# Optimization experiments

Measured on AMD Instinct MI355X. Metric: run time of the kernel, lower is better.

The kernel has to match this reference:

```python
"""Hybrid bidirectional encoder trunk (DEPTH layers), run on two request groups with shared weights.

Each layer: h = RMSNorm(x); one combined input projection of h is partitioned into three parallel
head groups: (A) a multi-scale centred pooling mixer (4 channel groups, windows 2/4/8/16),
(B) bidirectional grouped-query self-attention with per-head RMS-normalised q/k and 2-D axial rotary
positions on a GRID_W-wide token grid, swept in 128-query blocks, and (C) 4-head cross-attention into
256 memory tokens. Every group has its own SiLU gate path from the same projection. Gated group outputs
are concatenated, passed through one output projection, RMS-normalised (sandwich norm) and added to x.

Inputs:  x_prompt (BATCH, SEQ, D_MODEL), x_sample (DEC_BATCH, DEC_SEQ, D_MODEL),
         mem_prompt (BATCH, 256, D_MODEL), mem_sample (DEC_BATCH, 256, D_MODEL), per-layer stacked weights.
Outputs: (y_prompt (BATCH, SEQ, D_MODEL), y_sample (DEC_BATCH, DEC_SEQ, D_MODEL)).
"""
import jax, jax.numpy as jnp
from jax import lax
import numpy as np

D_MODEL = 1024
BATCH = 16
SEQ = 2048
DEPTH = 2
DEC_BATCH = 4
DEC_SEQ = 4096

GRID_W = 64
N_MEM = 256
HEAD_DIM = 64
N_HEADS = 8
N_KV_HEADS = 2
ATTN_W = N_HEADS * HEAD_DIM
KV_W = N_KV_HEADS * HEAD_DIM
POOL_W = 256
POOL_WINDOWS = (2, 4, 8, 16)
POOL_GROUP = POOL_W // len(POOL_WINDOWS)
N_XHEADS = 4
XATTN_W = N_XHEADS * HEAD_DIM
MIX_W = POOL_W + ATTN_W + XATTN_W
IN_W = 2 * POOL_W + 2 * ATTN_W + 2 * KV_W + 2 * XATTN_W
Q_BLOCK = 128
ROPE_THETA = 10000.0
ROPE_PAIRS = HEAD_DIM // 4
EPS = 1e-6


def rms_norm(x, g):
    xf = x.astype(jnp.float32)
    y = xf * lax.rsqrt(jnp.mean(xf * xf, axis=-1, keepdims=True) + EPS)
    return (y * g.astype(jnp.float32)).astype(x.dtype)


def axial_rope(T):
    rows = T // GRID_W
    row = jnp.repeat(jnp.arange(rows), GRID_W).astype(jnp.float32)
    col = jnp.tile(jnp.arange(GRID_W), rows).astype(jnp.float32)
    freqs = ROPE_THETA ** (-jnp.arange(ROPE_PAIRS, dtype=jnp.float32) / ROPE_PAIRS)
    ang = jnp.stack([row[:, None] * freqs, col[:, None] * freqs], axis=1)
    return jnp.cos(ang), jnp.sin(ang)


def apply_rope(x, cos, sin):
    B, T, H, D = x.shape
    xr = x.astype(jnp.float32).reshape(B, T, H, 2, 2, ROPE_PAIRS)
    a, b = xr[..., 0, :], xr[..., 1, :]
    c, s = cos[None, :, None], sin[None, :, None]
    out = jnp.stack([a * c - b * s, b * c + a * s], axis=-2)
    return out.reshape(B, T, H, D).astype(x.dtype)


def multiscale_pool(u, pool_w, pool_scale):
    B, T, _ = u.shape
    uf = u.astype(jnp.float32)
    cs = jnp.concatenate([jnp.zeros((B, 1, POOL_W), jnp.float32), jnp.cumsum(uf, axis=1)], axis=1)
    t = jnp.arange(T)
    outs = []
    for g, w in enumerate(POOL_WINDOWS):
        lo = jnp.clip(t - w // 2, 0, T)
        hi = jnp.clip(t + w - w // 2, 0, T)
        sl = slice(g * POOL_GROUP, (g + 1) * POOL_GROUP)
        csg = cs[:, :, sl]
        cnt = (hi - lo).astype(jnp.float32)[None, :, None]
        mean = (jnp.take(csg, hi, axis=1) - jnp.take(csg, lo, axis=1)) / cnt
        d = (mean - uf[:, :, sl]).astype(u.dtype)
        outs.append(jnp.einsum('btc,cd->btd', d, pool_w[g]))
    return jnp.concatenate(outs, axis=-1) * pool_scale


def block_self_attention(q, k, v):
    B, T, H, D = q.shape
    G = H // N_KV_HEADS
    nb = T // Q_BLOCK
    qb = q.reshape(B, nb, Q_BLOCK, N_KV_HEADS, G, D).transpose(1, 0, 2, 3, 4, 5)
    scale = D ** -0.5

    def one_block(qblk):
        s = jnp.einsum('bqkgd,bskd->bkgqs', qblk, k, preferred_element_type=jnp.float32) * scale
        p = jax.nn.softmax(s, axis=-1)
        return jnp.einsum('bkgqs,bskd->bqkgd', p.astype(v.dtype), v)

    o = lax.map(one_block, qb)
    return o.transpose(1, 0, 2, 3, 4, 5).reshape(B, T, H * D)


def memory_attention(q, k, v):
    B, T, XH, D = q.shape
    s = jnp.einsum('bthd,bmhd->bhtm', q, k, preferred_element_type=jnp.float32) * (D ** -0.5)
    p = jax.nn.softmax(s, axis=-1)
    return jnp.einsum('bhtm,bmhd->bthd', p.astype(v.dtype), v).reshape(B, T, XH * D)


SPLITS = [int(i) for i in np.cumsum([POOL_W, POOL_W, ATTN_W, KV_W, KV_W, ATTN_W, XATTN_W])]


def hybrid_layer(x, mem, cos, sin, norm_pre, norm_post, w_in, pool_w, pool_scale,
                 q_norm, k_norm, mem_norm, w_mem_kv, w_out):
    B, T, _ = x.shape
    h = rms_norm(x, norm_pre)
    z = jnp.einsum('btd,de->bte', h, w_in)
    u_pool, g_pool, q, k, v, g_attn, q_x, g_x = jnp.split(z, SPLITS, axis=-1)

    pool_out = multiscale_pool(u_pool, pool_w, pool_scale) * jax.nn.silu(g_pool)

    q = apply_rope(rms_norm(q.reshape(B, T, N_HEADS, HEAD_DIM), q_norm), cos, sin)
    k = apply_rope(rms_norm(k.reshape(B, T, N_KV_HEADS, HEAD_DIM), k_norm), cos, sin)
    v = v.reshape(B, T, N_KV_HEADS, HEAD_DIM)
    attn_out = block_self_attention(q, k, v) * jax.nn.silu(g_attn)

    mh = rms_norm(mem, mem_norm)
    kv_m = jnp.einsum('bmd,de->bme', mh, w_mem_kv)
    k_m, v_m = jnp.split(kv_m, [XATTN_W], axis=-1)
    M = mem.shape[1]
    x_out = memory_attention(q_x.reshape(B, T, N_XHEADS, HEAD_DIM),
                             k_m.reshape(B, M, N_XHEADS, HEAD_DIM),
                             v_m.reshape(B, M, N_XHEADS, HEAD_DIM)) * jax.nn.silu(g_x)

    mix = jnp.concatenate([pool_out, attn_out, x_out], axis=-1)
    y = jnp.einsum('bte,ed->btd', mix, w_out)
    return x + rms_norm(y, norm_post)


def run_trunk(x, mem, norm_pre, norm_post, w_in, pool_w, pool_scale,
              q_norm, k_norm, mem_norm, w_mem_kv, w_out):
    cos, sin = axial_rope(x.shape[1])
    for l in range(DEPTH):
        x = hybrid_layer(x, mem, cos, sin, norm_pre[l], norm_post[l], w_in[l], pool_w[l], pool_scale[l],
                         q_norm[l], k_norm[l], mem_norm[l], w_mem_kv[l], w_out[l])
    return x


def setup_inputs(seed: int = 0) -> dict:
    key = jax.random.key(seed)
    ks = jax.random.split(key, 16)
    f32 = jnp.float32

    def gain(k, shape):
        return 1.0 + 0.02 * jax.random.normal(k, shape, f32)

    return {
        "x_prompt": jax.random.normal(ks[0], (BATCH, SEQ, D_MODEL), f32),
        "x_sample": jax.random.normal(ks[1], (DEC_BATCH, DEC_SEQ, D_MODEL), f32),
        "mem_prompt": jax.random.normal(ks[2], (BATCH, N_MEM, D_MODEL), f32),
        "mem_sample": jax.random.normal(ks[3], (DEC_BATCH, N_MEM, D_MODEL), f32),
        "norm_pre": gain(ks[4], (DEPTH, D_MODEL)),
        "norm_post": gain(ks[5], (DEPTH, D_MODEL)),
        "w_in": jax.random.normal(ks[6], (DEPTH, D_MODEL, IN_W), f32) * D_MODEL ** -0.5,
        "pool_w": jax.random.normal(ks[7], (DEPTH, len(POOL_WINDOWS), POOL_GROUP, POOL_GROUP), f32) * POOL_GROUP ** -0.5,
        "pool_scale": 1.0 + 0.1 * jax.random.normal(ks[8], (DEPTH, POOL_W), f32),
        "q_norm": gain(ks[9], (DEPTH, HEAD_DIM)),
        "k_norm": gain(ks[10], (DEPTH, HEAD_DIM)),
        "mem_norm": gain(ks[11], (DEPTH, D_MODEL)),
        "w_mem_kv": jax.random.normal(ks[12], (DEPTH, D_MODEL, 2 * XATTN_W), f32) * D_MODEL ** -0.5,
        "w_out": jax.random.normal(ks[13], (DEPTH, MIX_W, D_MODEL), f32) * MIX_W ** -0.5,
    }


def reference(x_prompt, x_sample, mem_prompt, mem_sample, norm_pre, norm_post, w_in, pool_w, pool_scale,
              q_norm, k_norm, mem_norm, w_mem_kv, w_out):
    y_prompt = run_trunk(x_prompt, mem_prompt, norm_pre, norm_post, w_in, pool_w, pool_scale,
                         q_norm, k_norm, mem_norm, w_mem_kv, w_out)
    y_sample = run_trunk(x_sample, mem_sample, norm_pre, norm_post, w_in, pool_w, pool_scale,
                         q_norm, k_norm, mem_norm, w_mem_kv, w_out)
    return (y_prompt, y_sample)
```

## Files before the change

kernel.hip:

```cpp
#include <hip/hip_runtime.h>
#include <hip/hip_cooperative_groups.h>
#include <stdint.h>
#include <cstdio>
namespace cg = cooperative_groups;

typedef unsigned short bf16_t;
typedef short bf16x8 __attribute__((ext_vector_type(8)));
typedef float f32x4 __attribute__((ext_vector_type(4)));
typedef float f32x16 __attribute__((ext_vector_type(16)));
typedef unsigned u32x4 __attribute__((ext_vector_type(4)));
typedef unsigned u32x2 __attribute__((ext_vector_type(2)));
typedef __bf16 bf16x2_t __attribute__((ext_vector_type(2)));
typedef float f32x2_t __attribute__((ext_vector_type(2)));
#define DI __device__ __forceinline__

constexpr int NTOK = 49152;
constexpr int NPROMPT = 32768;
constexpr int DM = 1024;
constexpr int INW = 2304;
constexpr int NMEMTOK = 5120;
constexpr int DEPTH = 2;
constexpr float EPS = 1e-6f;
constexpr float L2E = 1.4426950408889634f;

// ... 34 lines not shown
    v += __shfl_xor(v, 1); v += __shfl_xor(v, 2); v += __shfl_xor(v, 4);
    v += __shfl_xor(v, 8); v += __shfl_xor(v, 16); v += __shfl_xor(v, 32);
    return v;
}
DI float xhalf_max(float v) {
    auto r = __builtin_amdgcn_permlane32_swap(__float_as_uint(v), __float_as_uint(v), false, false);
    return fmaxf(__uint_as_float(r[0]), __uint_as_float(r[1]));
}
DI float silu_f(float x) { return x * __builtin_amdgcn_rcpf(1.0f + __builtin_amdgcn_exp2f(-x * L2E)); }
DI f32x4 mfma16(bf16x8 a, bf16x8 b, f32x4 c) { return __builtin_amdgcn_mfma_f32_16x16x32_bf16(a, b, c, 0, 0, 0); }
DI f32x16 mfma32(bf16x8 a, bf16x8 b, f32x16 c) { return __builtin_amdgcn_mfma_f32_32x32x16_bf16(a, b, c, 0, 0, 0); }

DI void transpose_tile(const float* __restrict__ src, int ldn, bf16_t* __restrict__ dst, int ldk, int k0, int n0, unsigned char* smem) {
    float* tile = (float*)smem;
    const int tid = opaque_tid();
    __syncthreads();
#pragma unroll
    for (int i = 0; i < 2; ++i) {
        const int id = tid + 512 * i, r = id >> 4, c4 = id & 15;
        const f32x4 v = *(const f32x4*)(src + (size_t)(k0 + r) * ldn + n0 + c4 * 4);
        tile[r * 65 + c4 * 4 + 0] = v[0]; tile[r * 65 + c4 * 4 + 1] = v[1]; tile[r * 65 + c4 * 4 + 2] = v[2]; tile[r * 65 + c4 * 4 + 3] = v[3];
    }
    __syncthreads();
    {
        const int n = tid >> 3, kc = tid & 7;
        float v[8];
#pragma unroll
        for (int j = 0; j < 8; ++j) v[j] = tile[(kc * 8 + j) * 65 + n];
        u32x4 o; o.x = pk_bf16(v[0], v[1]); o.y = pk_bf16(v[2], v[3]); o.z = pk_bf16(v[4], v[5]); o.w = pk_bf16(v[6], v[7]);
        *(u32x4*)(dst + (size_t)(n0 + n) * ldk + k0 + kc * 8) = o;
    }
}

DI void rms_row_f32(const float* __restrict__ src, const float* __restrict__ g, bf16_t* __restrict__ dst, int lane) {
    f32x4 v[4]; float ss = 0.f;
#pragma unroll
    for (int j = 0; j < 4; ++j) { v[j] = *(const f32x4*)(src + j * 256 + lane * 4); ss += v[j][0] * v[j][0] + v[j][1] * v[j][1] + v[j][2] * v[j][2] + v[j][3] * v[j][3]; }
    ss = wave_sum(ss);
    const float r = rsqrtf(ss * (1.0f / 1024.0f) + EPS);
#pragma unroll
    for (int j = 0; j < 4; ++j) {
        const f32x4 gg = *(const f32x4*)(g + j * 256 + lane * 4);
        u32x2 o; o.x = pk_bf16(v[j][0] * r * gg[0], v[j][1] * r * gg[1]); o.y = pk_bf16(v[j][2] * r * gg[2], v[j][3] * r * gg[3]);
        *(u32x2*)(dst + j * 256 + lane * 4) = o;
    }
}

DI void rope_entry(int idx, float* table) {
    const int n = idx >> 4, pp = idx & 15;
    double fd = 1.0;
    for (int i = 0; i < pp; ++i) fd *= 0.5623413251903491;
    const float f = (float)fd;
    const float a = (float)n * f;
    double r = (double)a;
    const double k = rint(r * 0.15915494309189535);
    r -= k * 6.283185307179586;
    const double r2 = r * r;
    double sn = r, cs = 1.0, ts = r, tc = 1.0;
    for (int i = 1; i <= 16; ++i) {
        tc = -tc * r2 / (double)((2 * i - 1) * (2 * i));
        ts = -ts * r2 / (double)((2 * i) * (2 * i + 1));
        cs += tc; sn += ts;
    }
    table[idx * 2] = (float)cs; table[idx * 2 + 1] = (float)sn;
}

struct EpiArgs {
    bf16_t* C;
    bf16_t* VT;
    const float* qn; const float* kn; const float* rope;
// ... 71 lines not shown
#pragma unroll
            for (int fi = 0; fi < 4; ++fi) {
                u32x2 o; o.x = pk_bf16(acc[fi][ti][0], acc[fi][ti][1]); o.y = pk_bf16(acc[fi][ti][2], acc[fi][ti][3]);
                *(u32x2*)(rowp + fi * 16) = o;
            }
        }
    } else if (MODE == 2) {
        if (cb < 256) {
#pragma unroll
            for (int ti = 0; ti < TI; ++ti) {
                bf16_t* rowp = e.C + (size_t)(tokb + ti * 16) * 256 + cb + 4 * q4;
#pragma unroll
                for (int fi = 0; fi < 4; ++fi) {
                    u32x2 o; o.x = pk_bf16(acc[fi][ti][0], acc[fi][ti][1]); o.y = pk_bf16(acc[fi][ti][2], acc[fi][ti][3]);
                    *(u32x2*)(rowp + fi * 16) = o;
                }
            }
        } else {
            const int hx = (cb - 256) >> 6;
#pragma unroll
            for (int ti = 0; ti < TI; ++ti) {
                const int mt = tokb + ti * 16, b = mt >> 8, m = mt & 255;
                bf16_t* bp = e.VT + ((size_t)(b * 4 + hx) * 64) * 256 + m;
#pragma unroll
                for (int fi = 0; fi < 4; ++fi)
#pragma unroll
                    for (int i = 0; i < 4; ++i) bp[(size_t)(fi * 16 + 4 * q4 + i) * 256] = (bf16_t)(pk_bf16(acc[fi][ti][i], 0.f) & 0xffffu);
            }
        }
    } else {
        if (cb >= 512 && cb < 1152) {
            const bool isq = cb < 1024;
            const float* gn = isq ? e.qn : e.kn;
            const float osc = isq ? 0.125f : 1.0f;
            f32x4 g[4];
#pragma unroll
            for (int fi = 0; fi < 4; ++fi) g[fi] = *(const f32x4*)(gn + fi * 16 + 4 * q4);
#pragma unroll
            for (int ti = 0; ti < TI; ++ti) {
                const int tok = tokb + ti * 16;
                float ss = 0.f;
#pragma unroll
                for (int fi = 0; fi < 4; ++fi)
#pragma unroll
                    for (int i = 0; i < 4; ++i) ss += acc[fi][ti][i] * acc[fi][ti][i];
                ss += __shfl_xor(ss, 16); ss += __shfl_xor(ss, 32);
                const float rinv = rsqrtf(ss * (1.0f / 64.0f) + EPS);
                const int t = (tok < NPROMPT) ? (tok & 2047) : (tok & 4095);
                const int rowi = t >> 6, coli = t & 63;
                const f32x4* rt = (const f32x4*)(e.rope + (rowi * 16 + 4 * q4) * 2);
                const f32x4* ct = (const f32x4*)(e.rope + (coli * 16 + 4 * q4) * 2);
                const f32x4 r01 = rt[0], r23 = rt[1], c01 = ct[0], c23 = ct[1];
                const float rc[4] = {r01[0], r01[2], r23[0], r23[2]}, rs[4] = {r01[1], r01[3], r23[1], r23[3]};
                const float cc[4] = {c01[0], c01[2], c23[0], c23[2]}, cs[4] = {c01[1], c01[3], c23[1], c23[3]};
                float o[4][4];
#pragma unroll
                for (int i = 0; i < 4; ++i) {
                    const float a0 = acc[0][ti][i] * rinv * g[0][i], b0 = acc[1][ti][i] * rinv * g[1][i];
                    const float a1 = acc[2][ti][i] * rinv * g[2][i], b1 = acc[3][ti][i] * rinv * g[3][i];
                    o[0][i] = (a0 * rc[i] - b0 * rs[i]) * osc; o[1][i] = (b0 * rc[i] + a0 * rs[i]) * osc;
                    o[2][i] = (a1 * cc[i] - b1 * cs[i]) * osc; o[3][i] = (b1 * cc[i] + a1 * cs[i]) * osc;
                }
                bf16_t* rowp = e.C + (size_t)tok * INW + cb + 4 * q4;
#pragma unroll
                for (int fi = 0; fi < 4; ++fi) {
                    u32x2 w; w.x = pk_bf16(o[fi][0], o[fi][1]); w.y = pk_bf16(o[fi][2], o[fi][3]);
                    *(u32x2*)(rowp + fi * 16) = w;
                }
            }
        } else if (cb >= 1152 && cb < 1280) {
            const int kvh = (cb - 1152) >> 6;
#pragma unroll
            for (int ti = 0; ti < TI; ++ti) {
                const int tok = tokb + ti * 16;
                bf16_t* bp; size_t T;
                if (tok < NPROMPT) { const int b = tok >> 11, t = tok & 2047; T = 2048; bp = e.VT + ((size_t)(b * 2 + kvh) * 64) * 2048 + t; }
                else { const int b = (tok - NPROMPT) >> 12, t = tok & 4095; T = 4096; bp = e.VT + (size_t)NPROMPT * 128 + ((size_t)(b * 2 + kvh) * 64) * 4096 + t; }
#pragma unroll
                for (int fi = 0; fi < 4; ++fi)
#pragma unroll
                    for (int i = 0; i < 4; ++i) bp[(size_t)(fi * 16 + 4 * q4 + i) * T] = (bf16_t)(pk_bf16(acc[fi][ti][i], 0.f) & 0xffffu);
            }
        } else {
            const int kind = (cb < 256) ? 0 : ((cb >= 1792 && cb < 2048) ? 2 : 1);
#pragma unroll
            for (int ti = 0; ti < TI; ++ti) {
                bf16_t* rowp = e.C + (size_t)(tokb + ti * 16) * INW + cb + 4 * q4;
#pragma unroll
                for (int fi = 0; fi < 4; ++fi) {
                    float v[4];
#pragma unroll
                    for (int i = 0; i < 4; ++i) { const float x = acc[fi][ti][i]; v[i] = (kind == 0) ? x : ((kind == 2) ? x * 0.125f : silu_f(x)); }
                    u32x2 o; o.x = pk_bf16(v[0], v[1]); o.y = pk_bf16(v[2], v[3]);
                    *(u32x2*)(rowp + fi * 16) = o;
                }
            }
        }
    }
}

#define SB_() __builtin_amdgcn_sched_barrier(0)
#define KFRAG(KS, KB) (*(const bf16x8*)(kp + (KB) * 4096 + k_off + ((((KS) * 2 + h) ^ kswz) << 4)))
#define VFRAG(KK, DB) (*(const bf16x8*)(vp + (DB) * 4096 + v_off + ((((KK) * 2 + h) ^ vswz) << 4)))
#define EXP4(S, I0) { _Pragma("unroll") for (int i_ = (I0); i_ < (I0) + 4; ++i_) { S[i_] = __builtin_amdgcn_exp2f(S[i_] * L2E - mb); rs += S[i_]; } }
#define EXP4F(S, I0) { f32x2_t a_ = {S[(I0)], S[(I0) + 1]}, b_ = {S[(I0) + 2], S[(I0) + 3]}; \
        a_ = a_ * (f32x2_t){L2E, L2E} - (f32x2_t){mb, mb}; b_ = b_ * (f32x2_t){L2E, L2E} - (f32x2_t){mb, mb}; \
        S[(I0)] = __builtin_amdgcn_exp2f(a_.x); S[(I0) + 1] = __builtin_amdgcn_exp2f(a_.y); S[(I0) + 2] = __builtin_amdgcn_exp2f(b_.x); S[(I0) + 3] = __builtin_amdgcn_exp2f(b_.y); \
        rs2 += (f32x2_t){S[(I0)], S[(I0) + 1]} + (f32x2_t){S[(I0) + 2], S[(I0) + 3]}; }
#define EXPQ(S, I0) { if (FIXM) EXP4F(S, I0) else EXP4(S, I0) }
#define PACK8(S, I0) ({ u32x4 t_; t_.x = pk_bf16(S[(I0)], S[(I0) + 1]); t_.y = pk_bf16(S[(I0) + 2], S[(I0) + 3]); t_.z = pk_bf16(S[(I0) + 4], S[(I0) + 5]); t_.w = pk_bf16(S[(I0) + 6], S[(I0) + 7]); __builtin_bit_cast(bf16x8, t_); })
DI float max8(const f32x16& s, int i0, float mx) {
    mx = fmaxf(fmaxf(mx, s[i0]), s[i0 + 1]); mx = fmaxf(fmaxf(mx, s[i0 + 2]), s[i0 + 3]);
    mx = fmaxf(fmaxf(mx, s[i0 + 4]), s[i0 + 5]); mx = fmaxf(fmaxf(mx, s[i0 + 6]), s[i0 + 7]);
    return mx;
}
#define EXP2F(S, I0) { S[(I0)] = __builtin_amdgcn_exp2f(S[(I0)] * L2E - mb); S[(I0) + 1] = __builtin_amdgcn_exp2f(S[(I0) + 1] * L2E - mb); rs += S[(I0)] + S[(I0) + 1]; \
        asm volatile("" : "+v"(S[(I0)]), "+v"(S[(I0) + 1]), "+v"(rs)); }
#define PIN1(X) asm volatile("" : "+v"(X))
template <bool DO_PV, bool DO_QK>
DI void attn_step_fix(f32x16& s0, f32x16& s1, f32x16& n0, f32x16& n1, const bf16x8 (&pp)[4], bf16x8 (&pc)[4],
                      f32x16& o0, f32x16& o1, const float m, float& lsum, const bf16x8 (&qf)[4],
                      const unsigned char* kp, const unsigned char* vp, int k_off, int kswz, int v_off, int vswz, int h) {
    bf16x8 va0, vb0, va1, vb1, va2, vb2, va3, vb3, ka0, kb0, ka1, kb1, ka2, kb2, ka3, kb3;
    const float mb = m * L2E;
    float rs = 0.f;
    if (DO_PV) { va0 = VFRAG(0, 0); vb0 = VFRAG(0, 1); va1 = VFRAG(1, 0); vb1 = VFRAG(1, 1); }
    EXP2F(s0, 0);  if (DO_PV) { o0 = mfma32(va0, pp[0], o0); va2 = VFRAG(2, 0); vb2 = VFRAG(2, 1); } SB_();
    EXP2F(s0, 2);  if (DO_PV) { o1 = mfma32(vb0, pp[0], o1); va3 = VFRAG(3, 0); vb3 = VFRAG(3, 1); } SB_();
    EXP2F(s0, 4);  if (DO_PV) { o0 = mfma32(va1, pp[1], o0); } if (DO_QK) { ka0 = KFRAG(0, 0); kb0 = KFRAG(0, 1); } SB_();
    EXP2F(s0, 6);  if (DO_PV) { o1 = mfma32(vb1, pp[1], o1); } if (DO_QK) { ka1 = KFRAG(1, 0); kb1 = KFRAG(1, 1); } SB_();
    EXP2F(s0, 8);  if (DO_PV) { o0 = mfma32(va2, pp[2], o0); } SB_();
    EXP2F(s0, 10); if (DO_PV) { o1 = mfma32(vb2, pp[2], o1); } pc[0] = PACK8(s0, 0); PIN1(pc[0]); SB_();
    EXP2F(s0, 12); if (DO_PV) { o0 = mfma32(va3, pp[3], o0); } SB_();
    EXP2F(s0, 14); if (DO_PV) { o1 = mfma32(vb3, pp[3], o1); } SB_();
    EXP2F(s1, 0);  if (DO_QK) { n0 = mfma32(ka0, qf[0], (f32x16){0.f, 0.f, 0.f, 0.f, 0.f, 0.f, 0.f, 0.f, 0.f, 0.f, 0.f, 0.f, 0.f, 0.f, 0.f, 0.f}); ka2 = KFRAG(2, 0); kb2 = KFRAG(2, 1); } pc[1] = PACK8(s0, 8); PIN1(pc[1]); SB_();
    EXP2F(s1, 2);  if (DO_QK) { n1 = mfma32(kb0, qf[0], (f32x16){0.f, 0.f, 0.f, 0.f, 0.f, 0.f, 0.f, 0.f, 0.f, 0.f, 0.f, 0.f, 0.f, 0.f, 0.f, 0.f}); ka3 = KFRAG(3, 0); kb3 = KFRAG(3, 1); } SB_();
    EXP2F(s1, 4);  if (DO_QK) { n0 = mfma32(ka1, qf[1], n0); } SB_();
    EXP2F(s1, 6);  if (DO_QK) { n1 = mfma32(kb1, qf[1], n1); } SB_();
    EXP2F(s1, 8);  if (DO_QK) { n0 = mfma32(ka2, qf[2], n0); } pc[2] = PACK8(s1, 0); PIN1(pc[2]); SB_();
    EXP2F(s1, 10); if (DO_QK) { n1 = mfma32(kb2, qf[2], n1); } SB_();
    EXP2F(s1, 12); if (DO_QK) { n0 = mfma32(ka3, qf[3], n0); } SB_();
    EXP2F(s1, 14); if (DO_QK) { n1 = mfma32(kb3, qf[3], n1); } pc[3] = PACK8(s1, 8); PIN1(pc[3]);
    lsum += rs;
    SB_();
}
template <bool DO_PV, bool DO_QK, bool FIXM>
DI void attn_step(f32x16& s0, f32x16& s1, f32x16& n0, f32x16& n1, const bf16x8 (&pp)[4], bf16x8 (&pc)[4],
                  f32x16& o0, f32x16& o1, float& m, float& lsum, const bf16x8 (&qf)[4],
                  const unsigned char* kp, const unsigned char* vp, int k_off, int kswz, int v_off, int vswz, int h) {
    if (FIXM) { attn_step_fix<DO_PV, DO_QK>(s0, s1, n0, n1, pp, pc, o0, o1, m, lsum, qf, kp, vp, k_off, kswz, v_off, vswz, h); return; }
    bf16x8 va0, vb0, va1, vb1, va2, vb2, va3, vb3, ka0, kb0, ka1, kb1, ka2, kb2, ka3, kb3;
    if (DO_PV) { va0 = VFRAG(0, 0); vb0 = VFRAG(0, 1); va1 = VFRAG(1, 0); vb1 = VFRAG(1, 1); }
    float mx = s0[0];
    if (DO_PV) o0 = mfma32(va0, pp[0], o0);
    if (!FIXM) mx = max8(s0, 0, mx);
    SB_();
    if (DO_PV) { o1 = mfma32(vb0, pp[0], o1); va2 = VFRAG(2, 0); vb2 = VFRAG(2, 1); }
    if (!FIXM) mx = max8(s0, 8, mx);
    SB_();
    if (DO_PV) { o0 = mfma32(va1, pp[1], o0); va3 = VFRAG(3, 0); vb3 = VFRAG(3, 1); }
    if (!FIXM) mx = max8(s1, 0, mx);
    SB_();
    if (DO_PV) o1 = mfma32(vb1, pp[1], o1);
    bool need = false; float alpha = 1.0f;
    if (!FIXM) {
        mx = max8(s1, 8, mx);
        mx = xhalf_max(mx);
        need = mx > m + 5.5f;
        const float mnew = need ? mx : m;
        alpha = __builtin_amdgcn_exp2f((m - mnew) * L2E);
        m = mnew;
    }
    const float mb = m * L2E;
    float rs = 0.f; f32x2_t rs2 = {0.f, 0.f};
    SB_();
    if (DO_PV) o0 = mfma32(va2, pp[2], o0);
    if (DO_QK) { ka0 = KFRAG(0, 0); kb0 = KFRAG(0, 1); }
    EXPQ(s0, 0);
    SB_();
    if (DO_PV) o1 = mfma32(vb2, pp[2], o1);
    if (DO_QK) { ka1 = KFRAG(1, 0); kb1 = KFRAG(1, 1); }
    EXPQ(s0, 4);
    SB_();
    if (DO_PV) o0 = mfma32(va3, pp[3], o0);
    EXPQ(s0, 8);
    SB_();
    if (DO_PV) o1 = mfma32(vb3, pp[3], o1);
    EXPQ(s0, 12);
    SB_();
    if (DO_QK) { n0 = mfma32(ka0, qf[0], (f32x16){0.f, 0.f, 0.f, 0.f, 0.f, 0.f, 0.f, 0.f, 0.f, 0.f, 0.f, 0.f, 0.f, 0.f, 0.f, 0.f}); ka2 = KFRAG(2, 0); kb2 = KFRAG(2, 1); }
    EXPQ(s1, 0);
    SB_();
    if (DO_QK) { n1 = mfma32(kb0, qf[0], (f32x16){0.f, 0.f, 0.f, 0.f, 0.f, 0.f, 0.f, 0.f, 0.f, 0.f, 0.f, 0.f, 0.f, 0.f, 0.f, 0.f}); ka3 = KFRAG(3, 0); kb3 = KFRAG(3, 1); }
    EXPQ(s1, 4);
    SB_();
    if (DO_QK) n0 = mfma32(ka1, qf[1], n0);
    EXPQ(s1, 8);
    SB_();
    if (DO_QK) n1 = mfma32(kb1, qf[1], n1);
    EXPQ(s1, 12);
    SB_();
    if (DO_QK) n0 = mfma32(ka2, qf[2], n0);
    pc[0] = PACK8(s0, 0);
    SB_();
    if (DO_QK) n1 = mfma32(kb2, qf[2], n1);
    pc[1] = PACK8(s0, 8);
// ... 122 lines not shown
    {
        u32x4 kk[4], vv[4];
#pragma unroll
        for (int i = 0; i < 4; ++i) { kk[i] = *(const u32x4*)(K + (size_t)(lrow + 64 * i) * 256 + lc * 8); vv[i] = *(const u32x4*)(VT + (size_t)lrow * 256 + (i * 8 + lc) * 8); }
        __syncthreads();
#pragma unroll
        for (int i = 0; i < 4; ++i) { *(u32x4*)(smem + i * 16384 + st_off) = kk[i]; *(u32x4*)(smem + i * 16384 + 8192 + st_off) = vv[i]; }
    }
    const bf16_t* gp = G + (size_t)(wave * 32 + r) * INW + 4 * h;
    u32x2 gga[4], ggb[4];
#pragma unroll
    for (int gq = 0; gq < 4; ++gq) { gga[gq] = *(const u32x2*)(gp + 8 * gq); ggb[gq] = *(const u32x2*)(gp + 32 + 8 * gq); }
    __syncthreads();
    const int pr = (r & ~12) | ((r & 4) << 1) | ((r & 8) >> 1);
    const int kswz = (pr >> 1) & 7, vswz = (r >> 1) & 7;
    const int k_off = pr * 128, v_off = r * 128;
    f32x16 o0, o1;
#pragma unroll
    for (int i = 0; i < 16; ++i) { o0[i] = 0.f; o1[i] = 0.f; }
    float m = -1e30f, lsum = 0.f;
#pragma unroll 1
    for (int kt = 0; kt < 4; ++kt) {
        const unsigned char* kp = smem + kt * 16384;
        const unsigned char* vp = kp + 8192;
        f32x16 s0, s1;
        s0 = mfma32(KFRAG(0, 0), qf[0], (f32x16){0.f, 0.f, 0.f, 0.f, 0.f, 0.f, 0.f, 0.f, 0.f, 0.f, 0.f, 0.f, 0.f, 0.f, 0.f, 0.f});
        s1 = mfma32(KFRAG(0, 1), qf[0], (f32x16){0.f, 0.f, 0.f, 0.f, 0.f, 0.f, 0.f, 0.f, 0.f, 0.f, 0.f, 0.f, 0.f, 0.f, 0.f, 0.f});
#pragma unroll
        for (int ks = 1; ks < 4; ++ks) { s0 = mfma32(KFRAG(ks, 0), qf[ks], s0); s1 = mfma32(KFRAG(ks, 1), qf[ks], s1); }
        float mx = s0[0];
        mx = max8(s0, 0, mx); mx = max8(s0, 8, mx); mx = max8(s1, 0, mx); mx = max8(s1, 8, mx);
        mx = xhalf_max(mx);
        const float mnew = fmaxf(m, mx);
        const float alpha = __builtin_amdgcn_exp2f((m - mnew) * L2E);
        m = mnew;
        const float mb = mnew * L2E;
        float rs = 0.f;
#pragma unroll
        for (int i = 0; i < 16; ++i) { s0[i] = __builtin_amdgcn_exp2f(s0[i] * L2E - mb); s1[i] = __builtin_amdgcn_exp2f(s1[i] * L2E - mb); rs += s0[i] + s1[i]; }
        lsum = lsum * alpha + rs;
#pragma unroll
        for (int i = 0; i < 16; ++i) { o0[i] *= alpha; o1[i] *= alpha; }
        bf16x8 pf[4];
        pf[0] = PACK8(s0, 0); pf[1] = PACK8(s0, 8); pf[2] = PACK8(s1, 0); pf[3] = PACK8(s1, 8);
#pragma unroll
        for (int kk2 = 0; kk2 < 4; ++kk2) { o0 = mfma32(VFRAG(kk2, 0), pf[kk2], o0); o1 = mfma32(VFRAG(kk2, 1), pf[kk2], o1); }
    }
    const float lt = lsum + __shfl_xor(lsum, 32);
    const float inv = 1.0f / lt;
    bf16_t* op = O + (size_t)(wave * 32 + r) * 1024 + 4 * h;
#pragma unroll
    for (int gq = 0; gq < 4; ++gq) {
        {
            const u32x2 gg = gga[gq];
            u32x2 w;
            w.x = pk_bf16(o0[4 * gq] * inv * bflo(gg.x), o0[4 * gq + 1] * inv * bfhi(gg.x));
            w.y = pk_bf16(o0[4 * gq + 2] * inv * bflo(gg.y), o0[4 * gq + 3] * inv * bfhi(gg.y));
            *(u32x2*)(op + 8 * gq) = w;
        }
        {
            const u32x2 gg = ggb[gq];
            u32x2 w;
            w.x = pk_bf16(o1[4 * gq] * inv * bflo(gg.x), o1[4 * gq + 1] * inv * bfhi(gg.x));
            w.y = pk_bf16(o1[4 * gq + 2] * inv * bflo(gg.y), o1[4 * gq + 3] * inv * bfhi(gg.y));
            *(u32x2*)(op + 32 + 8 * gq) = w;
        }
    }
}

DI void pool_item(const bf16_t* __restrict__ Z, const bf16_t* __restrict__ PWT, const float* __restrict__ pscale, bf16_t* __restrict__ MIX,
                  int tokg0, unsigned char* smem) {
    const int tid = opaque_tid(), lane = tid & 63, wave = tid >> 6;
// ... 48 lines not shown
                o.w = pk_bf16(s[6] * icnt - bflo(c.w), s[7] * icnt - bfhi(c.w));
                df[t2][ks] = __builtin_bit_cast(bf16x8, o);
            }
        f32x4 acc[4][2];
#pragma unroll
        for (int i = 0; i < 4; ++i)
#pragma unroll
            for (int j = 0; j < 2; ++j) acc[i][j] = (f32x4){0.f, 0.f, 0.f, 0.f};
#pragma unroll
        for (int fi = 0; fi < 4; ++fi)
#pragma unroll
            for (int ks = 0; ks < 2; ++ks) {
                const bf16x8 wf = wfr[fi][ks];
#pragma unroll
                for (int t2 = 0; t2 < 2; ++t2) acc[fi][t2] = mfma16(wf, df[t2][ks], acc[fi][t2]);
            }
#pragma unroll
        for (int t2 = 0; t2 < 2; ++t2) {
            const size_t tok = (size_t)tokg0 + (th * 2 + t2) * 16 + r16;
#pragma unroll
            for (int fi = 0; fi < 4; ++fi) {
                const int n = g * 64 + fi * 16 + 4 * q4;
                const f32x4 ps = psr[fi];
                const u32x2 gg = ggr[t2][fi];
                u32x2 w;
                w.x = pk_bf16(acc[fi][t2][0] * ps[0] * bflo(gg.x), acc[fi][t2][1] * ps[1] * bfhi(gg.x));
                w.y = pk_bf16(acc[fi][t2][2] * ps[2] * bflo(gg.y), acc[fi][t2][3] * ps[3] * bfhi(gg.y));
                *(u32x2*)(MIX + tok * 1024 + n) = w;
            }
        }
    }
}

DI void post_row(const float* __restrict__ xsrc, bf16_t* __restrict__ yh, const float* __restrict__ gpost, const float* __restrict__ gpre_next,
                 float* __restrict__ xdst, bool last, int lane) {
    u32x4 yv[2]; f32x4 xv[4];
#pragma unroll
    for (int j = 0; j < 2; ++j) yv[j] = *(const u32x4*)(yh + j * 512 + lane * 8);
#pragma unroll
    for (int j = 0; j < 2; ++j) { xv[2 * j] = *(const f32x4*)(xsrc + j * 512 + lane * 8); xv[2 * j + 1] = *(const f32x4*)(xsrc + j * 512 + lane * 8 + 4); }
    float y[16];
#pragma unroll
    for (int j = 0; j < 2; ++j) {
        y[8 * j + 0] = bflo(yv[j].x); y[8 * j + 1] = bfhi(yv[j].x); y[8 * j + 2] = bflo(yv[j].y); y[8 * j + 3] = bfhi(yv[j].y);
        y[8 * j + 4] = bflo(yv[j].z); y[8 * j + 5] = bfhi(yv[j].z); y[8 * j + 6] = bflo(yv[j].w); y[8 * j + 7] = bfhi(yv[j].w);
    }
    float ss = 0.f;
#pragma unroll
    for (int i = 0; i < 16; ++i) ss += y[i] * y[i];
    ss = wave_sum(ss);
    const float r = rsqrtf(ss * (1.0f / 1024.0f) + EPS);
    float xn[16]; float ss2 = 0.f;
#pragma unroll
    for (int j = 0; j < 2; ++j) {
        const f32x4 g0 = *(const f32x4*)(gpost + j * 512 + lane * 8), g1 = *(const f32x4*)(gpost + j * 512 + lane * 8 + 4);
#pragma unroll
        for (int i = 0; i < 4; ++i) {
            xn[8 * j + i] = xv[2 * j][i] + y[8 * j + i] * r * g0[i];
            xn[8 * j + 4 + i] = xv[2 * j + 1][i] + y[8 * j + 4 + i] * r * g1[i];
        }
    }
#pragma unroll
    for (int i = 0; i < 16; ++i) ss2 += xn[i] * xn[i];
#pragma unroll
    for (int j = 0; j < 2; ++j) {
        *(f32x4*)(xdst + j * 512 + lane * 8) = (f32x4){xn[8 * j], xn[8 * j + 1], xn[8 * j + 2], xn[8 * j + 3]};
        *(f32x4*)(xdst + j * 512 + lane * 8 + 4) = (f32x4){xn[8 * j + 4], xn[8 * j + 5], xn[8 * j + 6], xn[8 * j + 7]};
    }
    if (!last) {
        ss2 = wave_sum(ss2);
        const float r2 = rsqrtf(ss2 * (1.0f / 1024.0f) + EPS);
#pragma unroll
        for (int j = 0; j < 2; ++j) {
// ... 76 lines not shown
    cg::grid_group grid = cg::this_grid();
    const int nb = gridDim.x, bid = blockIdx.x;
    if (threadIdx.x == 0) xb_words = make_uint4(0u, 0u, 0u, 0u);
    __syncthreads();
    XcdBarrier xb = xcd_barrier_post((unsigned*)(p.ws + OFF_BAR), (volatile LAS unsigned*)&xb_words);
    if (p.phase_end > 1000) grid.sync();
    for (int ph = p.phase_begin; ph < p.phase_end; ++ph) {
        const int tid = opaque_tid(), lane = tid & 63, wave = tid >> 6;
        unsigned char* ws = p.ws;
        bf16_t* H = (bf16_t*)(ws + OFF_H);
        bf16_t* Z = (bf16_t*)(ws + OFF_Z);
        bf16_t* VT = (bf16_t*)(ws + OFF_VT);
        bf16_t* MIX = (bf16_t*)(ws + OFF_MIX);
        bf16_t* WIN = (bf16_t*)(ws + OFF_WIN);
        bf16_t* WOUT = (bf16_t*)(ws + OFF_WOUT);
        bf16_t* WMEM = (bf16_t*)(ws + OFF_WMEM);
        bf16_t* PW = (bf16_t*)(ws + OFF_PW);
        bf16_t* MH = (bf16_t*)(ws + OFF_MH);
        bf16_t* KM = (bf16_t*)(ws + OFF_KM);
        bf16_t* VMT = (bf16_t*)(ws + OFF_VMT);
        float* ROPE = (float*)(ws + OFF_ROPE);
        if (ph == 0) {
            for (int i = bid; i < 1928; i += nb) {
                if (i < 1152) { const int l = i / 576, j = i % 576, kt = j / 36, ntile = j % 36;
                    transpose_tile(p.w_in + (size_t)l * DM * INW, INW, WIN + (size_t)l * INW * DM, DM, kt * 64, ntile * 64, smem);
                } else if (i < 1664) { const int ii = i - 1152, l = ii / 256, j = ii % 256, kt = j / 16, ntile = j % 16;
                    transpose_tile(p.w_out + (size_t)l * DM * DM, DM, WOUT + (size_t)l * DM * DM, DM, kt * 64, ntile * 64, smem);
                } else if (i < 1920) { const int ii = i - 1664, l = ii / 128, j = ii % 128, kt = j / 8, ntile = j % 8;
                    transpose_tile(p.w_mem_kv + (size_t)l * DM * 512, 512, WMEM + (size_t)l * 512 * DM, DM, kt * 64, ntile * 64, smem);
                } else { const int ii = i - 1920;
                    transpose_tile(p.pool_w + (size_t)ii * 4096, 64, PW + (size_t)ii * 4096, 64, 0, 0, smem);
                }
            }
            for (int i = bid * 8 + wave; i < NTOK + 2 * NMEMTOK; i += nb * 8) {
                if (i < NTOK) {
                    const float* src = (i < NPROMPT) ? p.x_prompt + (size_t)i * DM : p.x_sample + (size_t)(i - NPROMPT) * DM;
                    rms_row_f32(src, p.norm_pre, H + (size_t)i * DM, lane);
                } else {
                    const int ii = i - NTOK, l = ii / NMEMTOK, mt = ii % NMEMTOK;
                    const float* src = (mt < 4096) ? p.mem_prompt + (size_t)mt * DM : p.mem_sample + (size_t)(mt - 4096) * DM;
                    rms_row_f32(src, p.mem_norm + l * DM, MH + ((size_t)l * NMEMTOK + mt) * DM, lane);
                }
            }
            for (int i = bid * 512 + tid; i < 1024; i += nb * 512) rope_entry(i, ROPE);
        } else {
            const int l = (ph - 1) >> 2, sub = (ph - 1) & 3;
            if (sub == 0) {
                EpiArgs e; e.C = Z; e.VT = VT; e.qn = p.q_norm + l * 64; e.kn = p.k_norm + l * 64; e.rope = ROPE;
                const bf16_t* Wl = WIN + (size_t)l * INW * DM;
                EpiArgs e2; e2.C = KM + (size_t)l * NMEMTOK * 256; e2.VT = VMT + (size_t)l * NMEMTOK * 256; e2.qn = nullptr; e2.kn = nullptr; e2.rope = nullptr;
                const bf16_t* Wm = WMEM + (size_t)l * 512 * DM;
                const bf16_t* Am = MH + (size_t)l * NMEMTOK * DM;
                for (int i = bid; i < 1728 + 40; i += nb) {
                    if (i < 1728) {
                        const int j = i >> 3, mg = j / 72, rem = j % 72;
                        const int mt = (i & 7) * 24 + mg * 8 + (rem & 7), ntile = rem >> 3;
                        gemm_tile<0>(H, Wl, mt * 256, ntile * 256, e, smem);
                    } else {
                        const int j = i - 1728;
                        gemm_tile<2>(Am, Wm, (j >> 1) * 256, (j & 1) * 256, e2, smem);
                    }
                }
            } else if (sub == 1) {
                float gq = fabsf(p.q_norm[l * 64 + lane]), gk = fabsf(p.k_norm[l * 64 + lane]);
#pragma unroll
                for (int o = 1; o < 64; o <<= 1) { gq = fmaxf(gq, __shfl_xor(gq, o)); gk = fmaxf(gk, __shfl_xor(gk, o)); }
                const float mfix = 8.0f * gq * gk * 1.02f;
                const bool fixm = mfix < 20.0f;
                for (int i = bid; i < 3072; i += nb) {
                    if (i < 1536) {
                        int b, kvh, j, T; size_t tok0, vtb;
                        if (i < 512) { const int R = i >> 8, ip = i & 255, grp = ip & 7; j = R * 32 + (ip >> 3); b = grp >> 1; kvh = grp & 1; T = 4096;
                            tok0 = (size_t)NPROMPT + (size_t)b * 4096; vtb = (size_t)NPROMPT * 128 + ((size_t)(b * 2 + kvh) * 64) * 4096; }
                        else { const int ii = i - 512, R = ii >> 8, ip = ii & 255, grp = R * 8 + (ip & 7); j = ip >> 3; b = grp >> 1; kvh = grp & 1; T = 2048;
                            tok0 = (size_t)b * 2048; vtb = ((size_t)(b * 2 + kvh) * 64) * 2048; }
                        const int qblk = j >> 2, head = kvh * 4 + (j & 3);
                        const size_t q0 = tok0 + (size_t)qblk * 256;
                        if (fixm) attn_item<true>(Z + q0 * INW + 512 + head * 64, INW, Z + tok0 * INW + 1024 + kvh * 64, INW, VT + vtb, T, T,
                                  MIX + q0 * 1024 + 256 + head * 64, Z + q0 * INW + 1280 + head * 64, smem, mfix);
                        else attn_item<false>(Z + q0 * INW + 512 + head * 64, INW, Z + tok0 * INW + 1024 + kvh * 64, INW, VT + vtb, T, T,
                                  MIX + q0 * 1024 + 256 + head * 64, Z + q0 * INW + 1280 + head * 64, smem, 0.f);
                    } else if (i < 2304) {
                        const int ii = i - 1536, qb = ii >> 2, hx = ii & 3;
                        const size_t q0 = (size_t)qb * 256;
                        const int b = (q0 < NPROMPT) ? (int)(q0 >> 11) : 16 + (int)((q0 - NPROMPT) >> 12);
cross_item(Z + q0 * INW + 1792 + hx * 64, KM + ((size_t)l * NMEMTOK + (size_t)b * 256) * 256 + hx * 64,
                                   VMT + (size_t)l * NMEMTOK * 256 + ((size_t)(b * 4 + hx) * 64) * 256,
                                   MIX + q0 * 1024 + 768 + hx * 64, Z + q0 * INW + 2048 + hx * 64, smem);
                    } else {
                        pool_item(Z, PW + (size_t)l * 4 * 4096, p.pool_scale + l * 256, MIX, (i - 2304) * 64, smem);
                    }
                }
            } else if (sub == 2) {
                EpiArgs e; e.C = H; e.VT = nullptr; e.qn = nullptr; e.kn = nullptr; e.rope = nullptr;
                const bf16_t* Wl = WOUT + (size_t)l * DM * DM;
                for (int i = bid; i < 768; i += nb) {
                    const int j = i >> 3, mg = j >> 5, rem = j & 31;
                    const int mt = (i & 7) * 24 + mg * 8 + (rem & 7), ntile = rem >> 3;
                    gemm_tile<1>(MIX, Wl, mt * 256, ntile * 256, e, smem);
                }
            } else {
                const bool last = (l == DEPTH - 1);
                for (int i = bid * 8 + wave; i < NTOK; i += nb * 8) {
                    const float* xs = (l == 0) ? ((i < NPROMPT) ? p.x_prompt + (size_t)i * DM : p.x_sample + (size_t)(i - NPROMPT) * DM) : p.out + (size_t)i * DM;
                    post_row(xs, H + (size_t)i * DM, p.norm_post + l * DM, p.norm_pre + (last ? l : l + 1) * DM, p.out + (size_t)i * DM, last, lane);
                }
            }
        }
        if (ph + 1 < p.phase_end) xcd_barrier(xb);
    }
}

extern "C" void kernel_launch(void* const* d_in, const int* in_sizes, int n_in, void* d_out, int out_size, void* d_ws, size_t ws_size,
                              hipStream_t stream) {
    static int grid_blocks = 0;
    if (!grid_blocks) {
        int dev = 0, cus = 0, per_cu = 0;
        hipGetDevice(&dev);
        hipDeviceGetAttribute(&cus, hipDeviceAttributeMultiprocessorCount, dev);
        hipOccupancyMaxActiveBlocksPerMultiprocessor(&per_cu, fwd_megakernel, 512, 0);
        if (per_cu > 1) per_cu = 1;
        if (per_cu < 1) per_cu = 1;
        grid_blocks = cus * per_cu;
    }
    Params p{};
    p.x_prompt = (const float*)d_in[0]; p.x_sample = (const float*)d_in[1]; p.mem_prompt = (const float*)d_in[2]; p.mem_sample = (const float*)d_in[3];
    p.norm_pre = (const float*)d_in[4]; p.norm_post = (const float*)d_in[5]; p.w_in = (const float*)d_in[6]; p.pool_w = (const float*)d_in[7];
    p.pool_scale = (const float*)d_in[8]; p.q_norm = (const float*)d_in[9]; p.k_norm = (const float*)d_in[10]; p.mem_norm = (const float*)d_in[11];
    p.w_mem_kv = (const float*)d_in[12]; p.w_out = (const float*)d_in[13];
    p.out = (float*)d_out; p.ws = (unsigned char*)d_ws;
    p.phase_begin = 0; p.phase_end = 1 + 4 * DEPTH;
    if (ws_size < WS_TOTAL) { fprintf(stderr, "workspace too small: %zu < %zu\n", ws_size, (size_t)WS_TOTAL); return; }
    hipMemsetAsync((unsigned char*)d_ws + OFF_BAR, 0, BAR_BYTES, stream);
    void* args[] = {&p};
    hipError_t e = hipLaunchCooperativeKernel((void*)fwd_megakernel, dim3(grid_blocks), dim3(512), args, 0, stream);
    if (e != hipSuccess) fprintf(stderr, "cooperative launch failed: %s (grid %d)\n", hipGetErrorString(e), grid_blocks);
}
```

Baseline: 1.825 ms.

## Prefetch next row in RMS-norm loops and fold log2e into Q scaling

The row-wise RMS-norm prologue and post-norm residual loops now software-pipeline their loads, fetching the next row's data before finishing the current row so memory latency overlaps compute. Separately, log2(e) is folded into the Q scale (and cross-attention Q scale) in the projection epilogue. This removes a per-element multiply from every exp2 in the attention softmax, with the max thresholds and the fixed-max bound rescaled to the log2 domain. Risks are extra register pressure from holding two rows, and slightly different bf16 rounding of the pre-scaled Q.

```diff
diff --git a/kernel.hip b/kernel.hip
--- a/kernel.hip
+++ b/kernel.hip
@@ -90,10 +90,17 @@
     }
 }
 
-DI void rms_row_f32(const float* __restrict__ src, const float* __restrict__ g, bf16_t* __restrict__ dst, int lane) {
+struct RowIn { f32x4 v[4]; };
+DI RowIn rms_row_load(const float* __restrict__ src, int lane) {
+    RowIn r;
+#pragma unroll
+    for (int j = 0; j < 4; ++j) r.v[j] = *(const f32x4*)(src + j * 256 + lane * 4);
+    return r;
+}
+DI void rms_row_finish(const RowIn& in, const float* __restrict__ g, bf16_t* __restrict__ dst, int lane) {
     f32x4 v[4]; float ss = 0.f;
 #pragma unroll
-    for (int j = 0; j < 4; ++j) { v[j] = *(const f32x4*)(src + j * 256 + lane * 4); ss += v[j][0] * v[j][0] + v[j][1] * v[j][1] + v[j][2] * v[j][2] + v[j][3] * v[j][3]; }
+    for (int j = 0; j < 4; ++j) { v[j] = in.v[j]; ss += v[j][0] * v[j][0] + v[j][1] * v[j][1] + v[j][2] * v[j][2] + v[j][3] * v[j][3]; }
     ss = wave_sum(ss);
     const float r = rsqrtf(ss * (1.0f / 1024.0f) + EPS);
 #pragma unroll
@@ -231,7 +238,7 @@
         if (cb >= 512 && cb < 1152) {
             const bool isq = cb < 1024;
             const float* gn = isq ? e.qn : e.kn;
-            const float osc = isq ? 0.125f : 1.0f;
+            const float osc = isq ? 0.125f * L2E : 1.0f;
             f32x4 g[4];
 #pragma unroll
             for (int fi = 0; fi < 4; ++fi) g[fi] = *(const f32x4*)(gn + fi * 16 + 4 * q4);
@@ -289,7 +296,7 @@
                 for (int fi = 0; fi < 4; ++fi) {
                     float v[4];
 #pragma unroll
-                    for (int i = 0; i < 4; ++i) { const float x = acc[fi][ti][i]; v[i] = (kind == 0) ? x : ((kind == 2) ? x * 0.125f : silu_f(x)); }
+                    for (int i = 0; i < 4; ++i) { const float x = acc[fi][ti][i]; v[i] = (kind == 0) ? x : ((kind == 2) ? x * (0.125f * L2E) : silu_f(x)); }
                     u32x2 o; o.x = pk_bf16(v[0], v[1]); o.y = pk_bf16(v[2], v[3]);
                     *(u32x2*)(rowp + fi * 16) = o;
                 }
@@ -301,9 +308,9 @@
 #define SB_() __builtin_amdgcn_sched_barrier(0)
 #define KFRAG(KS, KB) (*(const bf16x8*)(kp + (KB) * 4096 + k_off + ((((KS) * 2 + h) ^ kswz) << 4)))
 #define VFRAG(KK, DB) (*(const bf16x8*)(vp + (DB) * 4096 + v_off + ((((KK) * 2 + h) ^ vswz) << 4)))
-#define EXP4(S, I0) { _Pragma("unroll") for (int i_ = (I0); i_ < (I0) + 4; ++i_) { S[i_] = __builtin_amdgcn_exp2f(S[i_] * L2E - mb); rs += S[i_]; } }
+#define EXP4(S, I0) { _Pragma("unroll") for (int i_ = (I0); i_ < (I0) + 4; ++i_) { S[i_] = __builtin_amdgcn_exp2f(S[i_] - mb); rs += S[i_]; } }
 #define EXP4F(S, I0) { f32x2_t a_ = {S[(I0)], S[(I0) + 1]}, b_ = {S[(I0) + 2], S[(I0) + 3]}; \
-        a_ = a_ * (f32x2_t){L2E, L2E} - (f32x2_t){mb, mb}; b_ = b_ * (f32x2_t){L2E, L2E} - (f32x2_t){mb, mb}; \
+        a_ = a_ - (f32x2_t){mb, mb}; b_ = b_ - (f32x2_t){mb, mb}; \
         S[(I0)] = __builtin_amdgcn_exp2f(a_.x); S[(I0) + 1] = __builtin_amdgcn_exp2f(a_.y); S[(I0) + 2] = __builtin_amdgcn_exp2f(b_.x); S[(I0) + 3] = __builtin_amdgcn_exp2f(b_.y); \
         rs2 += (f32x2_t){S[(I0)], S[(I0) + 1]} + (f32x2_t){S[(I0) + 2], S[(I0) + 3]}; }
 #define EXPQ(S, I0) { if (FIXM) EXP4F(S, I0) else EXP4(S, I0) }
@@ -313,7 +320,7 @@
     mx = fmaxf(fmaxf(mx, s[i0 + 4]), s[i0 + 5]); mx = fmaxf(fmaxf(mx, s[i0 + 6]), s[i0 + 7]);
     return mx;
 }
-#define EXP2F(S, I0) { S[(I0)] = __builtin_amdgcn_exp2f(S[(I0)] * L2E - mb); S[(I0) + 1] = __builtin_amdgcn_exp2f(S[(I0) + 1] * L2E - mb); rs += S[(I0)] + S[(I0) + 1]; \
+#define EXP2F(S, I0) { S[(I0)] = __builtin_amdgcn_exp2f(S[(I0)]); S[(I0) + 1] = __builtin_amdgcn_exp2f(S[(I0) + 1]); rs += S[(I0)] + S[(I0) + 1]; \
         asm volatile("" : "+v"(S[(I0)]), "+v"(S[(I0) + 1]), "+v"(rs)); }
 #define PIN1(X) asm volatile("" : "+v"(X))
 template <bool DO_PV, bool DO_QK>
@@ -321,7 +328,6 @@
                       f32x16& o0, f32x16& o1, const float m, float& lsum, const bf16x8 (&qf)[4],
                       const unsigned char* kp, const unsigned char* vp, int k_off, int kswz, int v_off, int vswz, int h) {
     bf16x8 va0, vb0, va1, vb1, va2, vb2, va3, vb3, ka0, kb0, ka1, kb1, ka2, kb2, ka3, kb3;
-    const float mb = m * L2E;
     float rs = 0.f;
     if (DO_PV) { va0 = VFRAG(0, 0); vb0 = VFRAG(0, 1); va1 = VFRAG(1, 0); vb1 = VFRAG(1, 1); }
     EXP2F(s0, 0);  if (DO_PV) { o0 = mfma32(va0, pp[0], o0); va2 = VFRAG(2, 0); vb2 = VFRAG(2, 1); } SB_();
@@ -365,12 +371,12 @@
     if (!FIXM) {
         mx = max8(s1, 8, mx);
         mx = xhalf_max(mx);
-        need = mx > m + 5.5f;
+        need = mx > m + 8.0f;
         const float mnew = need ? mx : m;
-        alpha = __builtin_amdgcn_exp2f((m - mnew) * L2E);
+        alpha = __builtin_amdgcn_exp2f(m - mnew);
         m = mnew;
     }
-    const float mb = m * L2E;
+    const float mb = m;
     float rs = 0.f; f32x2_t rs2 = {0.f, 0.f};
     SB_();
     if (DO_PV) o0 = mfma32(va2, pp[2], o0);
@@ -559,12 +565,12 @@
         mx = max8(s0, 0, mx); mx = max8(s0, 8, mx); mx = max8(s1, 0, mx); mx = max8(s1, 8, mx);
         mx = xhalf_max(mx);
         const float mnew = fmaxf(m, mx);
-        const float alpha = __builtin_amdgcn_exp2f((m - mnew) * L2E);
+        const float alpha = __builtin_amdgcn_exp2f(m - mnew);
         m = mnew;
-        const float mb = mnew * L2E;
+        const float mb = mnew;
         float rs = 0.f;
 #pragma unroll
-        for (int i = 0; i < 16; ++i) { s0[i] = __builtin_amdgcn_exp2f(s0[i] * L2E - mb); s1[i] = __builtin_amdgcn_exp2f(s1[i] * L2E - mb); rs += s0[i] + s1[i]; }
+        for (int i = 0; i < 16; ++i) { s0[i] = __builtin_amdgcn_exp2f(s0[i] - mb); s1[i] = __builtin_amdgcn_exp2f(s1[i] - mb); rs += s0[i] + s1[i]; }
         lsum = lsum * alpha + rs;
 #pragma unroll
         for (int i = 0; i < 16; ++i) { o0[i] *= alpha; o1[i] *= alpha; }
@@ -679,13 +685,22 @@
     }
 }
 
-DI void post_row(const float* __restrict__ xsrc, bf16_t* __restrict__ yh, const float* __restrict__ gpost, const float* __restrict__ gpre_next,
-                 float* __restrict__ xdst, bool last, int lane) {
+struct PostIn { u32x4 yv[2]; f32x4 xv[4]; };
+DI PostIn post_row_load(const float* __restrict__ xsrc, const bf16_t* __restrict__ yh, int lane) {
+    PostIn r;
+#pragma unroll
+    for (int j = 0; j < 2; ++j) r.yv[j] = *(const u32x4*)(yh + j * 512 + lane * 8);
+#pragma unroll
+    for (int j = 0; j < 2; ++j) { r.xv[2 * j] = *(const f32x4*)(xsrc + j * 512 + lane * 8); r.xv[2 * j + 1] = *(const f32x4*)(xsrc + j * 512 + lane * 8 + 4); }
+    return r;
+}
+DI void post_row_finish(const PostIn& in, bf16_t* __restrict__ yh, const float* __restrict__ gpost, const float* __restrict__ gpre_next,
+                        float* __restrict__ xdst, bool last, int lane) {
     u32x4 yv[2]; f32x4 xv[4];
 #pragma unroll
-    for (int j = 0; j < 2; ++j) yv[j] = *(const u32x4*)(yh + j * 512 + lane * 8);
-#pragma unroll
-    for (int j = 0; j < 2; ++j) { xv[2 * j] = *(const f32x4*)(xsrc + j * 512 + lane * 8); xv[2 * j + 1] = *(const f32x4*)(xsrc + j * 512 + lane * 8 + 4); }
+    for (int j = 0; j < 2; ++j) yv[j] = in.yv[j];
+#pragma unroll
+    for (int j = 0; j < 4; ++j) xv[j] = in.xv[j];
     float y[16];
 #pragma unroll
     for (int j = 0; j < 2; ++j) {
@@ -828,14 +843,24 @@
                     transpose_tile(p.pool_w + (size_t)ii * 4096, 64, PW + (size_t)ii * 4096, 64, 0, 0, smem);
                 }
             }
-            for (int i = bid * 8 + wave; i < NTOK + 2 * NMEMTOK; i += nb * 8) {
-                if (i < NTOK) {
-                    const float* src = (i < NPROMPT) ? p.x_prompt + (size_t)i * DM : p.x_sample + (size_t)(i - NPROMPT) * DM;
-                    rms_row_f32(src, p.norm_pre, H + (size_t)i * DM, lane);
-                } else {
-                    const int ii = i - NTOK, l = ii / NMEMTOK, mt = ii % NMEMTOK;
-                    const float* src = (mt < 4096) ? p.mem_prompt + (size_t)mt * DM : p.mem_sample + (size_t)(mt - 4096) * DM;
-                    rms_row_f32(src, p.mem_norm + l * DM, MH + ((size_t)l * NMEMTOK + mt) * DM, lane);
+            {
+                constexpr int NR = NTOK + 2 * NMEMTOK;
+                auto desc = [&](int i, const float*& src, const float*& g, bf16_t*& dst) {
+                    if (i < NTOK) { src = (i < NPROMPT) ? p.x_prompt + (size_t)i * DM : p.x_sample + (size_t)(i - NPROMPT) * DM; g = p.norm_pre; dst = H + (size_t)i * DM; }
+                    else { const int ii = i - NTOK, l = ii / NMEMTOK, mt = ii % NMEMTOK;
+                           src = (mt < 4096) ? p.mem_prompt + (size_t)mt * DM : p.mem_sample + (size_t)(mt - 4096) * DM; g = p.mem_norm + l * DM; dst = MH + ((size_t)l * NMEMTOK + mt) * DM; }
+                };
+                int i = bid * 8 + wave;
+                if (i < NR) {
+                    const float *s, *g; bf16_t* d; desc(i, s, g, d);
+                    RowIn cur = rms_row_load(s, lane);
+                    for (; i < NR; i += nb * 8) {
+                        const int in = (i + nb * 8 < NR) ? i + nb * 8 : NR - 1;
+                        const float *s2, *g2; bf16_t* d2; desc(in, s2, g2, d2);
+                        const RowIn nxt = rms_row_load(s2, lane);
+                        rms_row_finish(cur, g, d, lane);
+                        cur = nxt; g = g2; d = d2;
+                    }
                 }
             }
             for (int i = bid * 512 + tid; i < 1024; i += nb * 512) rope_entry(i, ROPE);
@@ -861,8 +886,8 @@
                 float gq = fabsf(p.q_norm[l * 64 + lane]), gk = fabsf(p.k_norm[l * 64 + lane]);
 #pragma unroll
                 for (int o = 1; o < 64; o <<= 1) { gq = fmaxf(gq, __shfl_xor(gq, o)); gk = fmaxf(gk, __shfl_xor(gk, o)); }
-                const float mfix = 8.0f * gq * gk * 1.02f;
-                const bool fixm = mfix < 20.0f;
+                const float mfix = 8.0f * gq * gk * 1.02f * L2E;
+                const bool fixm = mfix < 28.0f;
                 for (int i = bid; i < 3072; i += nb) {
                     if (i < 1536) {
                         int b, kvh, j, T; size_t tok0, vtb;
@@ -897,9 +922,17 @@
                 }
             } else {
                 const bool last = (l == DEPTH - 1);
-                for (int i = bid * 8 + wave; i < NTOK; i += nb * 8) {
-                    const float* xs = (l == 0) ? ((i < NPROMPT) ? p.x_prompt + (size_t)i * DM : p.x_sample + (size_t)(i - NPROMPT) * DM) : p.out + (size_t)i * DM;
-                    post_row(xs, H + (size_t)i * DM, p.norm_post + l * DM, p.norm_pre + (last ? l : l + 1) * DM, p.out + (size_t)i * DM, last, lane);
+                auto xsrc = [&](int i) -> const float* {
+                    return (l == 0) ? ((i < NPROMPT) ? p.x_prompt + (size_t)i * DM : p.x_sample + (size_t)(i - NPROMPT) * DM) : p.out + (size_t)i * DM; };
+                int i = bid * 8 + wave;
+                if (i < NTOK) {
+                    PostIn cur = post_row_load(xsrc(i), H + (size_t)i * DM, lane);
+                    for (; i < NTOK; i += nb * 8) {
+                        const int in = (i + nb * 8 < NTOK) ? i + nb * 8 : i;
+                        const PostIn nxt = post_row_load(xsrc(in), H + (size_t)in * DM, lane);
+                        post_row_finish(cur, H + (size_t)i * DM, p.norm_post + l * DM, p.norm_pre + (last ? l : l + 1) * DM, p.out + (size_t)i * DM, last, lane);
+                        cur = nxt;
+                    }
                 }
             }
         }
```

After: 1.779 ms. 1.03x faster.
